# Kernel optimization log

Measured on AMD Instinct MI355X. Metric: run time of the kernel, lower is better.

## Reference

```python
"""Hybrid decoder trunk: DEPTH layers, each with four parallel causal token mixers plus a squared-ReLU MLP.

Each layer: h = RMSNorm(x); one combined projection of h gives q/k/v for four mixers
(stick-breaking attention, dilated sliding-window attention, forgetting attention,
differential attention), FoX forget logits and per-branch gate logits. Every branch output
(256 wide) is projected to D_MODEL, the branches are merged by per-channel sigmoid gates, and
one output projection is added to the residual. Then x += W_down relu(W_up RMSNorm(x))^2.
A final RMSNorm is applied. Input x: (BATCH, SEQ, D_MODEL) float32. Output: same shape.
"""
import math
import jax, jax.numpy as jnp
from jax import lax
import numpy as np

D_MODEL = 1024
BATCH = 8
SEQ = 2048
DEPTH = 2

HEAD_DIM = 64
BLOCK_Q = 128
N_SB_HEADS = 4
DIL_PATTERNS = ((128, 1), (512, 4), (2048, 16))
N_DIL_GROUPS = len(DIL_PATTERNS)
N_DIL_HEADS = 4
N_FOX_HEADS = 4
N_DIFF_HEADS = 4
DIFF_QK_DIM = HEAD_DIM // 2
N_BRANCH = 4
BRANCH_WIDTH = 4 * HEAD_DIM
D_FF = 4 * D_MODEL
RMS_EPS = 1e-6
N_ALIBI = N_DIL_GROUPS * N_DIL_HEADS + N_DIFF_HEADS

SB_W = N_SB_HEADS * HEAD_DIM
DIL_W = N_DIL_GROUPS * N_DIL_HEADS * HEAD_DIM
FOX_W = N_FOX_HEADS * HEAD_DIM
DIFF_QK_W = N_DIFF_HEADS * 2 * DIFF_QK_DIM
DIFF_V_W = N_DIFF_HEADS * HEAD_DIM
GATE_W = N_BRANCH * D_MODEL
SPLIT_SIZES = (SB_W,) * 3 + (DIL_W,) * 3 + (FOX_W,) * 3 + (N_FOX_HEADS,) + (DIFF_QK_W, DIFF_QK_W, DIFF_V_W) + (GATE_W,)
D_IN = sum(SPLIT_SIZES)
SPLIT_OFFSETS = tuple(sum(SPLIT_SIZES[:i + 1]) for i in range(len(SPLIT_SIZES) - 1))


def rms_norm(x, g):
    xf = x.astype(jnp.float32)
    y = xf * lax.rsqrt(jnp.mean(xf * xf, axis=-1, keepdims=True) + RMS_EPS)
    return (y * g.astype(jnp.float32)).astype(x.dtype)


def alibi_slopes():
    return jnp.asarray(2.0 ** (-8.0 * np.arange(1, N_ALIBI + 1) / N_ALIBI), dtype=jnp.float32)


def _stick_breaking(q_blk, k, v, dist):
    z = jnp.einsum('bqhd,bshd->bhqs', q_blk, k).astype(jnp.float32) * (HEAD_DIM ** -0.5)
    strict = dist > 0
    log_keep = jnp.where(strict, jax.nn.log_sigmoid(-z), 0.0)
    log_between = lax.cumsum(log_keep, axis=3, reverse=True) - log_keep
    a = jnp.where(strict, jnp.exp(jax.nn.log_sigmoid(z) + log_between), 0.0)
    return jnp.einsum('bhqs,bshd->bqhd', a.astype(v.dtype), v)


def _dilated(q_blk, k, v, t_idx, slopes):
    outs, lses = [], []
    for g, (window, dil) in enumerate(DIL_PATTERNS):
        dists = dil * jnp.arange(window // dil + 1)
        idx = t_idx[:, None] - dists[None, :]
        valid = idx >= 0
        idx = jnp.maximum(idx, 0)
        kg = jnp.take(k[:, :, g], idx, axis=1)
        vg = jnp.take(v[:, :, g], idx, axis=1)
        s = jnp.einsum('bqhd,bqnhd->bhqn', q_blk[:, :, g], kg).astype(jnp.float32) * (HEAD_DIM ** -0.5)
        s = s - slopes[g][:, None, None] * dists.astype(jnp.float32)
        s = jnp.where(valid, s, -jnp.inf)
        lse = jax.nn.logsumexp(s, axis=-1)
        p = jnp.exp(s - lse[..., None])
        outs.append(jnp.einsum('bhqn,bqnhd->bqhd', p.astype(v.dtype), vg))
        lses.append(lse)
    alpha = jax.nn.softmax(jnp.stack(lses, axis=0), axis=0)
    alpha = jnp.transpose(alpha, (0, 1, 3, 2))[..., None]
    return jnp.sum(alpha.astype(v.dtype) * jnp.stack(outs, axis=0), axis=0)


def _forgetting(q_blk, k, v, cum_blk, cum, dist):
    s = jnp.einsum('bqhd,bshd->bhqs', q_blk, k).astype(jnp.float32) * (HEAD_DIM ** -0.5)
    s = s + jnp.transpose(cum_blk, (0, 2, 1))[..., None] - jnp.transpose(cum, (0, 2, 1))[:, :, None, :]
    p = jax.nn.softmax(jnp.where(dist >= 0, s, -jnp.inf), axis=-1)
    return jnp.einsum('bhqs,bshd->bqhd', p.astype(v.dtype), v)


def _differential(q_blk, k, v, dist, slopes, lam):
    s = jnp.einsum('bqhcd,bshcd->bchqs', q_blk, k).astype(jnp.float32) * (DIFF_QK_DIM ** -0.5)
    s = s - slopes[:, None, None] * dist.astype(jnp.float32)
    p = jax.nn.softmax(jnp.where(dist >= 0, s, -jnp.inf), axis=-1)
    w = p[:, 0] - lam * p[:, 1]
    return jnp.einsum('bhqs,bshd->bqhd', w.astype(v.dtype), v)


def _token_mixers(h, w_in, b_forget, lam, diff_g, diff_out_scale, slopes_dil, slopes_diff):
    bsz, seq, _ = h.shape
    proj = h @ w_in
    (qa, ka, va, qb, kb, vb, qc, kc, vc, f_logit, qd, kd, vd, gate_logit) = jnp.split(proj, SPLIT_OFFSETS, axis=-1)
    qa, ka, va = (a.reshape(bsz, seq, N_SB_HEADS, HEAD_DIM) for a in (qa, ka, va))
    qb, kb, vb = (a.reshape(bsz, seq, N_DIL_GROUPS, N_DIL_HEADS, HEAD_DIM) for a in (qb, kb, vb))
    qc, kc, vc = (a.reshape(bsz, seq, N_FOX_HEADS, HEAD_DIM) for a in (qc, kc, vc))
    qd, kd = (a.reshape(bsz, seq, N_DIFF_HEADS, 2, DIFF_QK_DIM) for a in (qd, kd))
    vd = vd.reshape(bsz, seq, N_DIFF_HEADS, HEAD_DIM)
    log_f = jax.nn.log_sigmoid(f_logit.astype(jnp.float32) + b_forget.astype(jnp.float32))
    cum = jnp.cumsum(log_f, axis=1)
    s_idx = jnp.arange(seq)

    def block(q0):
        t_idx = q0 + jnp.arange(BLOCK_Q)
        dist = t_idx[:, None] - s_idx[None, :]
        sl = lambda a: lax.dynamic_slice_in_dim(a, q0, BLOCK_Q, axis=1)
        return (_stick_breaking(sl(qa), ka, va, dist),
                _dilated(sl(qb), kb, vb, t_idx, slopes_dil),
                _forgetting(sl(qc), kc, vc, sl(cum), cum, dist),
                _differential(sl(qd), kd, vd, dist, slopes_diff, lam))

    o_a, o_b, o_c, o_d = lax.map(block, jnp.arange(seq // BLOCK_Q) * BLOCK_Q)
    unblock = lambda o: jnp.moveaxis(o, 0, 1).reshape(bsz, seq, o.shape[3], o.shape[4])
    o_d = rms_norm(unblock(o_d), diff_g) * diff_out_scale
    ys = jnp.stack([unblock(o_a), unblock(o_b), unblock(o_c), o_d], axis=2)
    return ys.reshape(bsz, seq, N_BRANCH, BRANCH_WIDTH), gate_logit


def setup_inputs(seed: int = 0) -> dict:
    key = jax.random.key(seed)
    ks = jax.random.split(key, 16)
    nrm = lambda k, shape, scale: jax.random.normal(k, shape, jnp.float32) * scale
    return {
        'x': nrm(ks[0], (BATCH, SEQ, D_MODEL), 1.0),
        'mix_norm_g': 1.0 + nrm(ks[1], (DEPTH, D_MODEL), 0.05),
        'w_in': nrm(ks[2], (DEPTH, D_MODEL, D_IN), D_MODEL ** -0.5),
        'b_forget': jax.random.uniform(ks[3], (DEPTH, N_FOX_HEADS), jnp.float32, 1.0, 4.0),
        'lambda_q1': nrm(ks[4], (DEPTH, DIFF_QK_DIM), 0.1),
        'lambda_k1': nrm(ks[5], (DEPTH, DIFF_QK_DIM), 0.1),
        'lambda_q2': nrm(ks[6], (DEPTH, DIFF_QK_DIM), 0.1),
        'lambda_k2': nrm(ks[7], (DEPTH, DIFF_QK_DIM), 0.1),
        'diff_norm_g': 1.0 + nrm(ks[8], (DEPTH, HEAD_DIM), 0.05),
        'w_branch': nrm(ks[9], (DEPTH, N_BRANCH, BRANCH_WIDTH, D_MODEL), BRANCH_WIDTH ** -0.5),
        'w_out': nrm(ks[10], (DEPTH, D_MODEL, D_MODEL), D_MODEL ** -0.5),
        'mlp_norm_g': 1.0 + nrm(ks[11], (DEPTH, D_MODEL), 0.05),
        'w_up': nrm(ks[12], (DEPTH, D_MODEL, D_FF), D_MODEL ** -0.5),
        'w_down': nrm(ks[13], (DEPTH, D_FF, D_MODEL), D_FF ** -0.5),
        'final_norm_g': 1.0 + nrm(ks[14], (D_MODEL,), 0.05),
    }


def reference(x, mix_norm_g, w_in, b_forget, lambda_q1, lambda_k1, lambda_q2, lambda_k2, diff_norm_g, w_branch, w_out, mlp_norm_g, w_up, w_down, final_norm_g):
    bsz, seq, _ = x.shape
    slopes = alibi_slopes()
    n0, n1 = N_DIL_HEADS, N_DIL_HEADS + N_DIFF_HEADS
    slopes_dil = jnp.stack([slopes[:n0], slopes[n1:n1 + N_DIL_HEADS], slopes[n1 + N_DIL_HEADS:]], axis=0)
    slopes_diff = slopes[n0:n1]
    for l in range(DEPTH):
        lambda_init = 0.8 - 0.6 * math.exp(-0.3 * l)
        lam = (jnp.exp(jnp.sum(lambda_q1[l].astype(jnp.float32) * lambda_k1[l].astype(jnp.float32)))
               - jnp.exp(jnp.sum(lambda_q2[l].astype(jnp.float32) * lambda_k2[l].astype(jnp.float32))) + lambda_init)
        h = rms_norm(x, mix_norm_g[l])
        ys, gate_logit = _token_mixers(h, w_in[l], b_forget[l], lam, diff_norm_g[l], 1.0 - lambda_init, slopes_dil, slopes_diff)
        branch = jnp.einsum('bsnc,ncd->bsnd', ys, w_branch[l])
        gates = jax.nn.sigmoid(gate_logit.reshape(bsz, seq, N_BRANCH, D_MODEL))
        x = x + jnp.sum(gates * branch, axis=2) @ w_out[l]
        h = rms_norm(x, mlp_norm_g[l])
        x = x + jnp.square(jax.nn.relu(h @ w_up[l])) @ w_down[l]
    return rms_norm(x, final_norm_g)
```

## Files before the change

kernel.hip:

```cpp
#include <hip/hip_runtime.h>
#include <hip/hip_cooperative_groups.h>
#include <cstdio>
#include <cstdint>
namespace cg = cooperative_groups;

#define LAS __attribute__((address_space(3)))
typedef unsigned short bf16_t;
typedef short bf16x8 __attribute__((ext_vector_type(8)));
typedef float f32x4 __attribute__((ext_vector_type(4)));
typedef float f32x16 __attribute__((ext_vector_type(16)));
typedef unsigned u32x4 __attribute__((ext_vector_type(4)));
typedef unsigned u32x2 __attribute__((ext_vector_type(2)));
typedef float f32x2_t __attribute__((ext_vector_type(2)));
typedef __bf16 bf16x2_t __attribute__((ext_vector_type(2)));

constexpr int DM = 1024, BATCH = 8, SEQ = 2048, DEPTH = 2, TOK = BATCH * SEQ, DFF = 4096, DIN = 8708;
constexpr int HT = TOK / 2;
constexpr int NPROJ = 35 * 256;
constexpr int LDQK = 12 * 256;
constexpr float LOG2E = 1.4426950408889634f, LN2 = 0.6931471805599453f;
constexpr float RMS_EPS = 1e-6f;

constexpr size_t MiB = 1u << 20;
constexpr size_t WS_CTL = 0, CTL_BYTES = 65536;
constexpr int CW_BAR = 4096;
constexpr size_t WS_SSQ = 1 * MiB;
constexpr size_t WS_WIN = 2 * MiB;
constexpr size_t WS_WUP = WS_WIN, WS_WDN = WS_WIN + 8 * MiB;
constexpr size_t WS_WB = 20 * MiB;
constexpr size_t WS_WOUT = 24 * MiB;
constexpr size_t WS_XB = 26 * MiB;
constexpr size_t WS_MERGED = 58 * MiB;
constexpr size_t WS_YS = 90 * MiB;
constexpr size_t WS_DILO = 106 * MiB;
constexpr size_t WS_LSE = 118 * MiB;
constexpr size_t WS_FL = 119 * MiB;
constexpr size_t WS_QK = 120 * MiB;
constexpr size_t WS_VT = 168 * MiB;
constexpr size_t WS_GATE = 192 * MiB;
constexpr size_t WS_HMLP = 120 * MiB;
constexpr size_t WS_END = 256 * MiB;

constexpr int LDS_BYTES = 147456;
constexpr int NWAVES = 8;

__device__ __forceinline__ unsigned cvtpk(float lo, float hi) { f32x2_t v = {lo, hi}; bf16x2_t b = __builtin_convertvector(v, bf16x2_t); return __builtin_bit_cast(unsigned, b); }
__device__ __forceinline__ float bflo(unsigned w) { return __uint_as_float(w << 16); }
__device__ __forceinline__ float bfhi(unsigned w) { return __uint_as_float(w & 0xffff0000u); }
__device__ __forceinline__ float ex2(float x) { return __builtin_amdgcn_exp2f(x); }
__device__ __forceinline__ float lg2(float x) { return __builtin_amdgcn_logf(x); }
__device__ __forceinline__ float x32_sum(float v) { auto r = __builtin_amdgcn_permlane32_swap(__float_as_uint(v), __float_as_uint(v), false, false); return __uint_as_float(r[0]) + __uint_as_float(r[1]); }
__device__ __forceinline__ float x32_max(float v) { auto r = __builtin_amdgcn_permlane32_swap(__float_as_uint(v), __float_as_uint(v), false, false); return fmaxf(__uint_as_float(r[0]), __uint_as_float(r[1])); }
__device__ __forceinline__ float x32_partner(float v, int hi) { auto r = __builtin_amdgcn_permlane32_swap(__float_as_uint(v), __float_as_uint(v), false, false); return hi ? __uint_as_float(r[0]) : __uint_as_float(r[1]); }
template <int X> __device__ __forceinline__ float swz_xor(float v) { return __uint_as_float((unsigned)__builtin_amdgcn_ds_swizzle((int)__float_as_uint(v), (X << 10) | 0x1f)); }
__device__ __forceinline__ float x16_sum(float v) { return v + swz_xor<16>(v); }
__device__ __forceinline__ float wave_sum(float v) { v += swz_xor<1>(v); v += swz_xor<2>(v); v += swz_xor<4>(v); v += swz_xor<8>(v); v += swz_xor<16>(v); return x32_sum(v); }

namespace pg8 {
constexpr int BM = 256, BK = 64, HALF = 128, HTB = HALF * BK * 2, STAGE_BYTES = 8 * HTB, NXCD = 8, WGM = 8;
__host__ __device__ __forceinline__ int lds_byte(int r, int c) { const int st = (r >> 4) * 2 + (c >> 5), rr = r & 15, cc = c & 31, ob = rr * 64 + cc * 2; return st * 1024 + (ob ^ (((ob >> 9) & 1) << 5)); }
__host__ __device__ __forceinline__ void stage_rc(int b, int& R, int& C) { const int st = b / 1024, sb = b % 1024, swz = sb ^ (((sb >> 9) & 1) << 5); R = (st >> 1) * 16 + swz / 64; C = (st & 1) * 32 + (swz % 64) / 2; }
__host__ __device__ __forceinline__ int perm32(int rho) { const int n = rho >> 4, i = rho & 15; return 8 * (i >> 2) + 4 * n + (i & 3); }

struct Unit { int pm, pn, aux; };
struct Gemm { const bf16_t* A; const bf16_t* Bt; int lda, ldb, K; long a_aux, b_aux; };

struct StaticOrder {
    int nM, nN, nwg, G, c;
    __device__ void init(int M, int N, int G_, int c_) { nM = M / BM; nN = N / BM; nwg = nM * nN; G = G_; c = c_; }
// ... 292 lines not shown
        *(u32x4*)(row + 256 * bj) = o; *(u32x4*)(row + 256 * (1 - bj)) = zero; }
    asm volatile("s_waitcnt lgkmcnt(0)" ::: "memory");
}

#define MFMA32(a, b, c) __builtin_amdgcn_mfma_f32_32x32x16_bf16((a), (b), (c), 0, 0, 0)
__device__ __forceinline__ bf16x8 ld16(const bf16_t* p) { return *(const bf16x8*)p; }
__device__ __forceinline__ bf16x8 pack8(const f32x16& s, int b) { u32x4 w; w.x = cvtpk(s[b], s[b + 1]); w.y = cvtpk(s[b + 2], s[b + 3]); w.z = cvtpk(s[b + 4], s[b + 5]); w.w = cvtpk(s[b + 6], s[b + 7]); return __builtin_bit_cast(bf16x8, w); }
__device__ __forceinline__ int crow(int r, int hi) { return (r & 3) + 8 * (r >> 2) + 4 * hi; }
__device__ __forceinline__ void store_o(bf16_t* orow, const f32x16& o0, const f32x16& o1, int hi) {
#pragma unroll
    for (int g = 0; g < 4; ++g) {
        u32x2 a; a.x = cvtpk(o0[4 * g], o0[4 * g + 1]); a.y = cvtpk(o0[4 * g + 2], o0[4 * g + 3]); *(u32x2*)(orow + 8 * g + 4 * hi) = a;
        u32x2 b; b.x = cvtpk(o1[4 * g], o1[4 * g + 1]); b.y = cvtpk(o1[4 * g + 2], o1[4 * g + 3]); *(u32x2*)(orow + 32 + 8 * g + 4 * hi) = b; }
}

struct KFrag { bf16x8 k[4]; };
struct VFrag { bf16x8 v[4]; };
__device__ __forceinline__ void k_load(KFrag& f, const bf16_t* Ks, int kb, int r32, int hi) {
    const bf16_t* kp = Ks + (size_t)(kb * 32 + r32) * LDQK + hi * 8;
#pragma unroll
    for (int ds = 0; ds < 4; ++ds) f.k[ds] = ld16(kp + ds * 16);
}
__device__ __forceinline__ void v_load(VFrag& f, const bf16_t* VTs, int kb, int r32, int hi) {
    const bf16_t* vp = VTs + (size_t)r32 * SEQ + kb * 32 + hi * 8;
    f.v[0] = ld16(vp); f.v[1] = ld16(vp + 16); f.v[2] = ld16(vp + 32 * SEQ); f.v[3] = ld16(vp + 32 * SEQ + 16);
}
__device__ __forceinline__ void q_load(bf16x8 (&qf)[4], const bf16_t* Qs, int qb, int r32, int hi) {
    const bf16_t* qp = Qs + (size_t)(qb * 32 + r32) * LDQK + hi * 8;
#pragma unroll
    for (int ds = 0; ds < 4; ++ds) qf[ds] = ld16(qp + ds * 16);
}

template <int MODE>
__device__ __forceinline__ void sm_unit(const bf16_t* Qs, const bf16_t* Ks, const bf16_t* VTs, int qb, int kb_lo, float slope2, const LAS float* cl,
                                        f32x16& o0, f32x16& o1, float& m_out, float& l_out, int lane) {
    const int r32 = lane & 31, hi = lane >> 5;
    constexpr float SC2 = 0.125f * LOG2E;
    bf16x8 qf[4]; q_load(qf, Qs, qb, r32, hi);
    KFrag nx; k_load(nx, Ks, qb, r32, hi);
    float m = -INFINITY, l = 0.f;
#pragma unroll
    for (int i = 0; i < 16; ++i) { o0[i] = 0.f; o1[i] = 0.f; }
    for (int kb = qb; kb >= kb_lo; --kb) {
        const KFrag cu = nx; VFrag cv; v_load(cv, VTs, kb, r32, hi);
        if (kb > kb_lo) k_load(nx, Ks, kb - 1, r32, hi);
        f32x16 s;
#pragma unroll
        for (int i = 0; i < 16; ++i) s[i] = 0.f;
#pragma unroll
        for (int ds = 0; ds < 4; ++ds) s = MFMA32(cu.k[ds], qf[ds], s);
        const int d0 = (qb - kb) * 32 + r32;
        if (MODE == 0) {
#pragma unroll
            for (int r = 0; r < 16; ++r) { const float v = s[r] * SC2 + cl[33 * kb + crow(r, hi)]; s[r] = (crow(r, hi) <= d0) ? v : -INFINITY; }
        } else {
#pragma unroll
            for (int r = 0; r < 16; ++r) { const int dist = d0 - crow(r, hi); const float v = s[r] * SC2 - slope2 * (float)dist; s[r] = ((unsigned)dist <= 128u) ? v : -INFINITY; }
        }
        float mt = fmaxf(fmaxf(s[0], s[1]), fmaxf(s[2], s[3]));
#pragma unroll
        for (int r = 4; r < 16; r += 4) mt = fmaxf(mt, fmaxf(fmaxf(s[r], s[r + 1]), fmaxf(s[r + 2], s[r + 3])));
        mt = x32_max(mt);
        const float mn = fmaxf(m, mt), alpha = ex2(m - mn);
        float ps = 0.f;
#pragma unroll
        for (int r = 0; r < 16; ++r) { const float p = ex2(s[r] - mn); s[r] = p; ps += p; }
        l = l * alpha + ps; m = mn;
#pragma unroll
        for (int i = 0; i < 16; ++i) { o0[i] *= alpha; o1[i] *= alpha; }
        const bf16x8 pf0 = pack8(s, 0), pf1 = pack8(s, 8);
        o0 = MFMA32(cv.v[0], pf0, o0); o0 = MFMA32(cv.v[1], pf1, o0); o1 = MFMA32(cv.v[2], pf0, o1); o1 = MFMA32(cv.v[3], pf1, o1);
    }
    l = x32_sum(l);
    m_out = m; l_out = l;
}

__device__ __forceinline__ void diff_unit(const bf16_t* Qs, const bf16_t* Ks, const bf16_t* VTs, int qb, float slope2, float lam, f32x16& r0, f32x16& r1, int lane) {
    const int r32 = lane & 31, hi = lane >> 5;
    constexpr float SC2 = 0.17677669529663687f * LOG2E;
    bf16x8 qf[4]; q_load(qf, Qs, qb, r32, hi);
    KFrag nx; k_load(nx, Ks, qb, r32, hi);
    float m[2] = {-INFINITY, -INFINITY}, l[2] = {0.f, 0.f};
    f32x16 o[2][2];
#pragma unroll
    for (int i = 0; i < 16; ++i) { o[0][0][i] = 0.f; o[0][1][i] = 0.f; o[1][0][i] = 0.f; o[1][1][i] = 0.f; }
    for (int kb = qb; kb >= 0; --kb) {
        const KFrag cu = nx; VFrag cv; v_load(cv, VTs, kb, r32, hi);
        if (kb > 0) k_load(nx, Ks, kb - 1, r32, hi);
        const int d0 = (qb - kb) * 32 + r32;
#pragma unroll
        for (int c = 0; c < 2; ++c) {
            f32x16 s;
#pragma unroll
            for (int i = 0; i < 16; ++i) s[i] = 0.f;
            s = MFMA32(cu.k[2 * c], qf[2 * c], s); s = MFMA32(cu.k[2 * c + 1], qf[2 * c + 1], s);
#pragma unroll
            for (int r = 0; r < 16; ++r) { const int dist = d0 - crow(r, hi); const float v = s[r] * SC2 - slope2 * (float)dist; s[r] = (dist >= 0) ? v : -INFINITY; }
            float mt = fmaxf(fmaxf(s[0], s[1]), fmaxf(s[2], s[3]));
#pragma unroll
            for (int r = 4; r < 16; r += 4) mt = fmaxf(mt, fmaxf(fmaxf(s[r], s[r + 1]), fmaxf(s[r + 2], s[r + 3])));
            mt = x32_max(mt);
            const float mn = fmaxf(m[c], mt), alpha = ex2(m[c] - mn);
            float ps = 0.f;
#pragma unroll
            for (int r = 0; r < 16; ++r) { const float p = ex2(s[r] - mn); s[r] = p; ps += p; }
            l[c] = l[c] * alpha + ps; m[c] = mn;
#pragma unroll
            for (int i = 0; i < 16; ++i) { o[c][0][i] *= alpha; o[c][1][i] *= alpha; }
            const bf16x8 pf0 = pack8(s, 0), pf1 = pack8(s, 8);
            o[c][0] = MFMA32(cv.v[0], pf0, o[c][0]); o[c][0] = MFMA32(cv.v[1], pf1, o[c][0]); o[c][1] = MFMA32(cv.v[2], pf0, o[c][1]); o[c][1] = MFMA32(cv.v[3], pf1, o[c][1]);
        }
    }
    l[0] = x32_sum(l[0]); l[1] = x32_sum(l[1]);
    const float i0 = 1.0f / l[0], i1 = lam / l[1];
#pragma unroll
    for (int i = 0; i < 16; ++i) { r0[i] = o[0][0][i] * i0 - o[1][0][i] * i1; r1[i] = o[0][1][i] * i0 - o[1][1][i] * i1; }
}

__device__ __forceinline__ void sb_unit(const bf16_t* Qs, const bf16_t* Ks, const bf16_t* VTs, int qb, f32x16& o0, f32x16& o1, int lane) {
    const int r32 = lane & 31, hi = lane >> 5;
    constexpr float SC2 = 0.125f * LOG2E;
    bf16x8 qf[4]; q_load(qf, Qs, qb, r32, hi);
    KFrag nx; k_load(nx, Ks, qb, r32, hi);
    float R = 0.f;
#pragma unroll
    for (int i = 0; i < 16; ++i) { o0[i] = 0.f; o1[i] = 0.f; }
    for (int kb = qb; kb >= 0; --kb) {
        const KFrag cu = nx; VFrag cv; v_load(cv, VTs, kb, r32, hi);
        if (kb > 0) k_load(nx, Ks, kb - 1, r32, hi);
        f32x16 s;
#pragma unroll
        for (int i = 0; i < 16; ++i) s[i] = 0.f;
#pragma unroll
        for (int ds = 0; ds < 4; ++ds) s = MFMA32(cu.k[ds], qf[ds], s);
        float lk[16], ls[16];
        const int d0 = (qb - kb) * 32 + r32;
#pragma unroll
        for (int r = 0; r < 16; ++r) { const float z2 = s[r] * SC2; const float sp = fmaxf(z2, 0.f) + lg2(1.0f + ex2(-fabsf(z2))); const bool valid = crow(r, hi) < d0; lk[r] = valid ? -sp : 0.f; ls[r] = valid ? (z2 - sp) : -INFINITY; }
        float e[16], tq[4], pq[4];
#pragma unroll
        for (int g = 0; g < 4; ++g) { e[4 * g + 3] = 0.f; e[4 * g + 2] = lk[4 * g + 3]; e[4 * g + 1] = e[4 * g + 2] + lk[4 * g + 2]; e[4 * g] = e[4 * g + 1] + lk[4 * g + 1]; tq[g] = e[4 * g] + lk[4 * g]; }
#pragma unroll
        for (int g = 0; g < 4; ++g) pq[g] = x32_partner(tq[g], hi);
        float cs[4]; cs[3] = 0.f; cs[2] = tq[3] + pq[3]; cs[1] = cs[2] + (tq[2] + pq[2]); cs[0] = cs[1] + (tq[1] + pq[1]);
        const float total = cs[0] + (tq[0] + pq[0]);
#pragma unroll
        for (int g = 0; g < 4; ++g) { const float later = R + cs[g] + (hi == 0 ? pq[g] : 0.f);
#pragma unroll
            for (int i = 0; i < 4; ++i) s[4 * g + i] = ex2(ls[4 * g + i] + e[4 * g + i] + later); }
// ... 114 lines not shown
    }

    for (int layer = 0; layer < DEPTH; ++layer) {
        for (int rep = 0; rep < REP_CONV; ++rep) {
            PHASE_VARS();
            bf16_t* WIN = (bf16_t*)(ws + WS_WIN); bf16_t* WB = (bf16_t*)(ws + WS_WB); bf16_t* WOUT = (bf16_t*)(ws + WS_WOUT);
            const float* w_in = PP->w_in + (size_t)layer * DM * DIN; const float* mg = PP->mix_g + (size_t)layer * DM;
            const float* wb = PP->w_branch + (size_t)layer * 4 * 256 * DM; const float* wo = PP->w_out + (size_t)layer * DM * DM;
            constexpr int I_IN = (DM / 64) * (NPROJ / 32), I_B = (256 / 64) * (DM / 32), I_O = (DM / 64) * (DM / 32);
            for (int it = gw; it < I_IN + 4 * I_B + I_O; it += NGW) {
                int r = it;
                if (r < I_IN) { transpose_item<1>(w_in, DM, NPROJ, DIN, mg, WIN, scr, r, lane); continue; } r -= I_IN;
                if (r < 4 * I_B) { const int n = r / I_B; branch_item(wb + (size_t)n * 256 * DM, n, WB, scr, r % I_B, lane); continue; } r -= 4 * I_B;
                transpose_item<0>(wo, DM, DM, DM, nullptr, WOUT, scr, r, lane);
            }
        }
        if (layer == 0) grid.sync(); else GSYNC();

        for (int half = 0; half < 2; ++half) {
#ifndef NO_P1
            for (int rep = 0; rep < REP_P1; ++rep) {
                PHASE_VARS();
                const int rb = half * HT;
                pg8::Gemm g{(const bf16_t*)(ws + WS_XB) + (size_t)rb * DM, (const bf16_t*)(ws + WS_WIN), DM, DM, DM, 0, 0};
                pg8::StaticOrder S; S.init(HT, NPROJ, G, bx);
                pg8::EpiProj E{(const float*)(ws + WS_SSQ), rb, (bf16_t*)(ws + WS_QK), (bf16_t*)(ws + WS_VT), (float*)(ws + WS_FL), (bf16_t*)(ws + WS_GATE)};
                pg8::gemm_phase<pg8::EpiProj, pg8::StaticOrder, true>(lds, g, S, E);
            }
#endif
            GSYNC();
#ifndef NO_P2
            for (int rep = 0; rep < REP_P2; ++rep) {
                PHASE_VARS();
                const float lam_init = (layer == 0) ? 0.2f : 0.35550906759093115f;
                unsigned* ctr = (unsigned*)(ws + WS_CTL) + 64 * (1 + layer * 2 + half + 4 * rep);
                const int r32 = lane & 31, hi = lane >> 5;
                float lam;
                { const float a = (lane < 32) ? PP->lq1[layer * 32 + lane] * PP->lk1[layer * 32 + lane] : 0.f, b = (lane < 32) ? PP->lq2[layer * 32 + lane] * PP->lk2[layer * 32 + lane] : 0.f;
                  lam = __expf(wave_sum(a)) - __expf(wave_sum(b)) + lam_init; }
                for (;;) {
                    int idx = 0; if (lane == 0) idx = (int)atomicAdd(ctr, 1u); idx = __builtin_amdgcn_readfirstlane(idx);
                    if (idx >= 6144) break;
                    KParamsPtr PU = OPQ_PP(); unsigned char* wsu = PU->ws;
                    bf16_t* YS = (bf16_t*)(wsu + WS_YS); bf16_t* DILO = (bf16_t*)(wsu + WS_DILO); float* LSE = (float*)(wsu + WS_LSE); const float* FL = (const float*)(wsu + WS_FL);
                    const bf16_t* QK = (const bf16_t*)(wsu + WS_QK); const bf16_t* VT = (const bf16_t*)(wsu + WS_VT);
                    if (idx < 3072) {
                        int qb, type, bh;
                        if (idx < 2048) { qb = 63 - (idx >> 5); type = 1 + ((idx >> 4) & 1); bh = idx & 15; } else { const int i1 = idx - 2048; qb = 63 - (i1 >> 4); type = 0; bh = i1 & 15; }
                        const int b = bh >> 2, h = bh & 3;
                        const size_t rowb = (size_t)b * SEQ;
                        const int t = qb * 32 + r32;
                        if (type == 0) {
                            f32x16 o0, o1;
                            sb_unit(QK + rowb * LDQK + 0 * 256 + h * 64, QK + rowb * LDQK + 1 * 256 + h * 64, VT + ((size_t)(b * 24 + h) * 64) * SEQ, qb, o0, o1, lane);
                            store_o(YS + (rowb + t) * DM + 0 * 256 + h * 64, o0, o1, hi);
                        } else if (type == 1) {
                            const float slope = exp2f(-8.0f * (float)(5 + h) / 16.0f);
                            f32x16 r0, r1;
                            diff_unit(QK + rowb * LDQK + 10 * 256 + h * 64, QK + rowb * LDQK + 11 * 256 + h * 64, VT + ((size_t)(b * 24 + 20 + h) * 64) * SEQ, qb, slope * LOG2E, lam, r0, r1, lane);
                            float ss = 0.f;
#pragma unroll
                            for (int i = 0; i < 16; ++i) ss += r0[i] * r0[i] + r1[i] * r1[i];
                            ss = x32_sum(ss);
                            const float rn = __builtin_amdgcn_rsqf(ss * (1.0f / 64.0f) + RMS_EPS) * (1.0f - lam_init);
                            const float* dg = PP->diff_g + layer * 64;
#pragma unroll
                            for (int i = 0; i < 16; ++i) { const int d = crow(i, hi); r0[i] *= rn * dg[d]; r1[i] *= rn * dg[32 + d]; }
                            store_o(YS + (rowb + t) * DM + 3 * 256 + h * 64, r0, r1, hi);
                        } else {
                            LAS float* cl = scr;
                            const float bf = PP->b_forget[layer * 4 + h];
                            float run = 0.f;
                            if (lane <= qb) {
                                const float* fp = FL + (rowb + 32 * lane) * 4 + h;
#pragma unroll 8
                                for (int i = 0; i < 32; ++i) { const float y = fp[4 * i] + bf; const float lf = fminf(y, 0.f) - __logf(1.0f + __expf(-fabsf(y))); run += lf; cl[33 * lane + i] = run; }
                            }
                            float incl = run;
#pragma unroll
                            for (int o = 1; o < 64; o <<= 1) { const float tt = __uint_as_float((unsigned)__builtin_amdgcn_ds_bpermute((lane - o) << 2, (int)__float_as_uint(incl))); if (lane >= o) incl += tt; }
                            const float excl = incl - run;
                            if (lane <= qb) {
#pragma unroll 8
                                for (int i = 0; i < 32; ++i) cl[33 * lane + i] = -(cl[33 * lane + i] + excl) * LOG2E;
                            }
                            asm volatile("s_waitcnt lgkmcnt(0)" ::: "memory");
                            f32x16 o0, o1; float m, l;
                            sm_unit<0>(QK + rowb * LDQK + 8 * 256 + h * 64, QK + rowb * LDQK + 9 * 256 + h * 64, VT + ((size_t)(b * 24 + 16 + h) * 64) * SEQ, qb, 0, 0.f, cl, o0, o1, m, l, lane);
                            const float inv = 1.0f / l;
#pragma unroll
                            for (int i = 0; i < 16; ++i) { o0[i] *= inv; o1[i] *= inv; }
                            store_o(YS + (rowb + t) * DM + 2 * 256 + h * 64, o0, o1, hi);
                            asm volatile("s_waitcnt lgkmcnt(0)" ::: "memory");
                        }
                    } else {
                        const int i2 = idx - 3072, j = i2 & 63, gh = (i2 >> 6) % 12, b = i2 / 768, gI = gh >> 2, h = gh & 3;
                        const int rsh = 2 * gI, r = 1 << rsh, sl = SEQ >> rsh, nubsh = 6 - rsh, rho = j >> nubsh, ub = j & ((1 << nubsh) - 1);
                        const int sidx = (gI == 0) ? h : (gI == 1 ? 8 + h : 12 + h);
                        const float slope = exp2f(-8.0f * (float)(sidx + 1) / 16.0f);
                        const size_t rowb = (size_t)b * SEQ + (size_t)rho * sl;
                        f32x16 o0, o1; float m, l;
                        const int kb_lo = (ub - 4 > 0) ? ub - 4 : 0;
                        sm_unit<1>(QK + rowb * LDQK + (2 + gI) * 256 + h * 64, QK + rowb * LDQK + (5 + gI) * 256 + h * 64,
                                   VT + ((size_t)(b * 24 + 4 + 4 * gI + h) * 64) * SEQ + (size_t)rho * sl, ub, kb_lo, slope * (float)r * LOG2E, nullptr, o0, o1, m, l, lane);
                        const float inv = 1.0f / l;
#pragma unroll
                        for (int i = 0; i < 16; ++i) { o0[i] *= inv; o1[i] *= inv; }
                        const int u = ub * 32 + r32; const size_t tok = (size_t)b * SEQ + (size_t)u * r + rho;
                        store_o(DILO + tok * 768 + gI * 256 + h * 64, o0, o1, hi);
                        if (hi == 0) LSE[tok * 12 + gI * 4 + h] = (m + lg2(l)) * LN2;
                    }
                }
            }
#endif
            GSYNC();
            {
                PHASE_VARS();
                bf16_t* YS = (bf16_t*)(ws + WS_YS); const bf16_t* DILO = (const bf16_t*)(ws + WS_DILO); const float* LSE = (const float*)(ws + WS_LSE);
                for (int row = gw; row < HT; row += NGW) {
                    const int h = lane >> 4;
                    const float l0 = LSE[(size_t)row * 12 + h], l1 = LSE[(size_t)row * 12 + 4 + h], l2 = LSE[(size_t)row * 12 + 8 + h];
                    const float mx = fmaxf(l0, fmaxf(l1, l2)); const float e0 = __expf(l0 - mx), e1 = __expf(l1 - mx), e2 = __expf(l2 - mx); const float inv = 1.0f / (e0 + e1 + e2);
                    const u32x2 a = *(const u32x2*)(DILO + (size_t)row * 768 + 4 * lane), b = *(const u32x2*)(DILO + (size_t)row * 768 + 256 + 4 * lane), c = *(const u32x2*)(DILO + (size_t)row * 768 + 512 + 4 * lane);
                    const float w0 = e0 * inv, w1 = e1 * inv, w2 = e2 * inv;
                    u32x2 o; o.x = cvtpk(w0 * bflo(a.x) + w1 * bflo(b.x) + w2 * bflo(c.x), w0 * bfhi(a.x) + w1 * bfhi(b.x) + w2 * bfhi(c.x));
                    o.y = cvtpk(w0 * bflo(a.y) + w1 * bflo(b.y) + w2 * bflo(c.y), w0 * bfhi(a.y) + w1 * bfhi(b.y) + w2 * bfhi(c.y));
                    *(u32x2*)(YS + (size_t)row * DM + 256 + 4 * lane) = o;
                }
            }
            GSYNC();
#ifndef NO_P3
            for (int rep = 0; rep < REP_P3; ++rep) {
                PHASE_VARS();
                pg8::Gemm g{(const bf16_t*)(ws + WS_YS), (const bf16_t*)(ws + WS_WB), DM, 512, 512, 512 * 2, (long)8 * 256 * 512 * 2};
                pg8::BranchOrder S{bx, G};
                pg8::EpiBranch E{(const bf16_t*)(ws + WS_GATE), (bf16_t*)(ws + WS_MERGED), half * HT};
                pg8::gemm_phase<pg8::EpiBranch, pg8::BranchOrder, false>(lds, g, S, E);
            }
#endif
            GSYNC();
        }
#ifndef NO_P4
        for (int rep = 0; rep < REP_CONV; ++rep) {
            PHASE_VARS();
            bf16_t* WUP = (bf16_t*)(ws + WS_WUP); bf16_t* WDN = (bf16_t*)(ws + WS_WDN);
            const float* wu = PP->w_up + (size_t)layer * DM * DFF; const float* wd = PP->w_down + (size_t)layer * DFF * DM; const float* mg = PP->mlp_g + (size_t)layer * DM;
            constexpr int I_U = (DM / 64) * (DFF / 32), I_D = (DFF / 64) * (DM / 32);
            for (int it = gw; it < I_U + I_D; it += NGW) {
                if (it < I_U) transpose_item<0>(wu, DM, DFF, DFF, mg, WUP, scr, it, lane);
                else transpose_item<0>(wd, DFF, DM, DM, nullptr, WDN, scr, it - I_U, lane);
            }
            __syncthreads();
        }
        {
            PHASE_VARS();
            pg8::Gemm g{(const bf16_t*)(ws + WS_MERGED), (const bf16_t*)(ws + WS_WOUT), DM, DM, DM, 0, 0};
            pg8::StaticOrder S; S.init(TOK, DM, G, bx);
            pg8::EpiResid E{PP->out, (bf16_t*)(ws + WS_XB), (float*)(ws + WS_SSQ)};
            pg8::gemm_phase<pg8::EpiResid, pg8::StaticOrder, false>(lds, g, S, E);
        }
// ... 17 lines not shown
            pg8::EpiResid E{PP->out, (bf16_t*)(ws + WS_XB), (float*)(ws + WS_SSQ)};
            pg8::gemm_phase<pg8::EpiResid, pg8::StaticOrder, false>(lds, g, S, E);
        }
#endif
        GSYNC();
    }
    {
        PHASE_VARS();
        float* X = PP->out;
        for (int row = gw; row < TOK; row += NGW) {
            f32x4* xo = (f32x4*)(X + (size_t)row * DM) + lane; const f32x4* gp = (const f32x4*)PP->final_g + lane;
            f32x4 v[4]; float s = 0.f;
#pragma unroll
            for (int j = 0; j < 4; ++j) { v[j] = xo[64 * j]; s += (v[j][0] * v[j][0] + v[j][1] * v[j][1]) + (v[j][2] * v[j][2] + v[j][3] * v[j][3]); }
            const float rstd = __builtin_amdgcn_rsqf(wave_sum(s) * (1.0f / DM) + RMS_EPS);
#pragma unroll
            for (int j = 0; j < 4; ++j) xo[64 * j] = v[j] * rstd * gp[64 * j];
        }
    }
}

extern "C" void kernel_launch(void* const* d_in, const int* in_sizes, int n_in, void* d_out, int out_size, void* d_ws, size_t ws_size, hipStream_t stream) {
    static int grid = 0;
    if (grid == 0) {
        if (n_in != 15 || in_sizes[0] != TOK * DM || out_size != TOK * DM || ws_size < WS_END) { fprintf(stderr, "kernel_launch: unexpected shapes / workspace (n_in %d, ws %zu)\n", n_in, ws_size); grid = -1; return; }
        int dev = 0, cus = 0, per_cu = 0;
        hipGetDevice(&dev); hipDeviceGetAttribute(&cus, hipDeviceAttributeMultiprocessorCount, dev);
        hipFuncSetAttribute((const void*)fwd_mega, hipFuncAttributeMaxDynamicSharedMemorySize, LDS_BYTES);
        hipOccupancyMaxActiveBlocksPerMultiprocessor(&per_cu, (const void*)fwd_mega, NWAVES * 64, LDS_BYTES);
        (void)hipGetLastError();
        if (per_cu < 1) per_cu = 1;
        grid = cus;
        if (grid > 256) grid = 256;
    }
    if (grid < 0) return;
    hipMemsetAsync((char*)d_ws + WS_CTL, 0, CTL_BYTES, stream);
    Params p{};
    p.x = (const float*)d_in[0]; p.mix_g = (const float*)d_in[1]; p.w_in = (const float*)d_in[2]; p.b_forget = (const float*)d_in[3];
    p.lq1 = (const float*)d_in[4]; p.lk1 = (const float*)d_in[5]; p.lq2 = (const float*)d_in[6]; p.lk2 = (const float*)d_in[7];
    p.diff_g = (const float*)d_in[8]; p.w_branch = (const float*)d_in[9]; p.w_out = (const float*)d_in[10]; p.mlp_g = (const float*)d_in[11];
    p.w_up = (const float*)d_in[12]; p.w_down = (const float*)d_in[13]; p.final_g = (const float*)d_in[14];
    p.out = (float*)d_out; p.ws = (unsigned char*)d_ws;
    void* args[] = {&p};
    hipError_t e = hipLaunchCooperativeKernel((const void*)fwd_mega, dim3(grid), dim3(NWAVES * 64), args, LDS_BYTES, stream);
    if (e != hipSuccess) fprintf(stderr, "cooperative launch failed: %s (grid %d)\n", hipGetErrorString(e), grid);
}
```

Before: 2.342 ms.

## Split long causal attention rows into key chunks with per-XCD work queues

Long-query-block forgetting and differential attention work items are split into two key-range chunks. Each chunk stores partial outputs and log-sum-exp values, and the merge phase combines them. The differential attention is also decomposed into two independent softmax units on the generic sm_unit path, with the lambda subtraction and RMS norm moved into the merge phase. Work is distributed through eight per-XCD atomic counters so that co-located blocks share K/V data in cache. This is meant to improve load balance and tail latency, at the cost of extra scratch traffic, a heavier merge pass, and a requirement that the grid be a multiple of 8.

Measured after the change: 2.251 ms. 3.9% less time.

```diff
diff --git a/kernel.hip b/kernel.hip
--- a/kernel.hip
+++ b/kernel.hip
@@ -34,7 +34,8 @@
 constexpr size_t WS_YS = 90 * MiB;
 constexpr size_t WS_DILO = 106 * MiB;
 constexpr size_t WS_LSE = 118 * MiB;
-constexpr size_t WS_FL = 119 * MiB;
+constexpr size_t WS_LSE2 = 118 * MiB + 512 * 1024;
+constexpr size_t WS_FL = 119 * MiB + 512 * 1024;
 constexpr size_t WS_QK = 120 * MiB;
 constexpr size_t WS_VT = 168 * MiB;
 constexpr size_t WS_GATE = 192 * MiB;
@@ -393,30 +394,45 @@
 }
 
 template <int MODE>
-__device__ __forceinline__ void sm_unit(const bf16_t* Qs, const bf16_t* Ks, const bf16_t* VTs, int qb, int kb_lo, float slope2, const LAS float* cl,
+__device__ __forceinline__ void sm_unit(const bf16_t* Qs, const bf16_t* Ks, const bf16_t* VTs, int qb, int kb_hi, int kb_lo, float slope2, const LAS float* cl,
                                         f32x16& o0, f32x16& o1, float& m_out, float& l_out, int lane) {
     const int r32 = lane & 31, hi = lane >> 5;
-    constexpr float SC2 = 0.125f * LOG2E;
-    bf16x8 qf[4]; q_load(qf, Qs, qb, r32, hi);
-    KFrag nx; k_load(nx, Ks, qb, r32, hi);
+    constexpr int NDS = (MODE == 2) ? 2 : 4;
+    constexpr float SC2 = ((MODE == 2) ? 0.17677669529663687f : 0.125f) * LOG2E;
+    bf16x8 qf[NDS];
+    { const bf16_t* qp = Qs + (size_t)(qb * 32 + r32) * LDQK + hi * 8;
+#pragma unroll
+      for (int ds = 0; ds < NDS; ++ds) qf[ds] = ld16(qp + ds * 16); }
+    bf16x8 nk[NDS];
+    { const bf16_t* kp = Ks + (size_t)(kb_hi * 32 + r32) * LDQK + hi * 8;
+#pragma unroll
+      for (int ds = 0; ds < NDS; ++ds) nk[ds] = ld16(kp + ds * 16); }
     float m = -INFINITY, l = 0.f;
 #pragma unroll
     for (int i = 0; i < 16; ++i) { o0[i] = 0.f; o1[i] = 0.f; }
-    for (int kb = qb; kb >= kb_lo; --kb) {
-        const KFrag cu = nx; VFrag cv; v_load(cv, VTs, kb, r32, hi);
-        if (kb > kb_lo) k_load(nx, Ks, kb - 1, r32, hi);
+    for (int kb = kb_hi; kb >= kb_lo; --kb) {
+        bf16x8 ck[NDS];
+#pragma unroll
+        for (int ds = 0; ds < NDS; ++ds) ck[ds] = nk[ds];
+        VFrag cv; v_load(cv, VTs, kb, r32, hi);
+        if (kb > kb_lo) { const bf16_t* kp = Ks + (size_t)((kb - 1) * 32 + r32) * LDQK + hi * 8;
+#pragma unroll
+            for (int ds = 0; ds < NDS; ++ds) nk[ds] = ld16(kp + ds * 16); }
         f32x16 s;
 #pragma unroll
         for (int i = 0; i < 16; ++i) s[i] = 0.f;
 #pragma unroll
-        for (int ds = 0; ds < 4; ++ds) s = MFMA32(cu.k[ds], qf[ds], s);
+        for (int ds = 0; ds < NDS; ++ds) s = MFMA32(ck[ds], qf[ds], s);
         const int d0 = (qb - kb) * 32 + r32;
         if (MODE == 0) {
 #pragma unroll
             for (int r = 0; r < 16; ++r) { const float v = s[r] * SC2 + cl[33 * kb + crow(r, hi)]; s[r] = (crow(r, hi) <= d0) ? v : -INFINITY; }
+        } else if (MODE == 1) {
+#pragma unroll
+            for (int r = 0; r < 16; ++r) { const int dist = d0 - crow(r, hi); const float v = s[r] * SC2 - slope2 * (float)dist; s[r] = ((unsigned)dist <= 128u) ? v : -INFINITY; }
         } else {
 #pragma unroll
-            for (int r = 0; r < 16; ++r) { const int dist = d0 - crow(r, hi); const float v = s[r] * SC2 - slope2 * (float)dist; s[r] = ((unsigned)dist <= 128u) ? v : -INFINITY; }
+            for (int r = 0; r < 16; ++r) { const int dist = d0 - crow(r, hi); const float v = s[r] * SC2 - slope2 * (float)dist; s[r] = (dist >= 0) ? v : -INFINITY; }
         }
         float mt = fmaxf(fmaxf(s[0], s[1]), fmaxf(s[2], s[3]));
 #pragma unroll
@@ -434,48 +450,6 @@
     }
     l = x32_sum(l);
     m_out = m; l_out = l;
-}
-
-__device__ __forceinline__ void diff_unit(const bf16_t* Qs, const bf16_t* Ks, const bf16_t* VTs, int qb, float slope2, float lam, f32x16& r0, f32x16& r1, int lane) {
-    const int r32 = lane & 31, hi = lane >> 5;
-    constexpr float SC2 = 0.17677669529663687f * LOG2E;
-    bf16x8 qf[4]; q_load(qf, Qs, qb, r32, hi);
-    KFrag nx; k_load(nx, Ks, qb, r32, hi);
-    float m[2] = {-INFINITY, -INFINITY}, l[2] = {0.f, 0.f};
-    f32x16 o[2][2];
-#pragma unroll
-    for (int i = 0; i < 16; ++i) { o[0][0][i] = 0.f; o[0][1][i] = 0.f; o[1][0][i] = 0.f; o[1][1][i] = 0.f; }
-    for (int kb = qb; kb >= 0; --kb) {
-        const KFrag cu = nx; VFrag cv; v_load(cv, VTs, kb, r32, hi);
-        if (kb > 0) k_load(nx, Ks, kb - 1, r32, hi);
-        const int d0 = (qb - kb) * 32 + r32;
-#pragma unroll
-        for (int c = 0; c < 2; ++c) {
-            f32x16 s;
-#pragma unroll
-            for (int i = 0; i < 16; ++i) s[i] = 0.f;
-            s = MFMA32(cu.k[2 * c], qf[2 * c], s); s = MFMA32(cu.k[2 * c + 1], qf[2 * c + 1], s);
-#pragma unroll
-            for (int r = 0; r < 16; ++r) { const int dist = d0 - crow(r, hi); const float v = s[r] * SC2 - slope2 * (float)dist; s[r] = (dist >= 0) ? v : -INFINITY; }
-            float mt = fmaxf(fmaxf(s[0], s[1]), fmaxf(s[2], s[3]));
-#pragma unroll
-            for (int r = 4; r < 16; r += 4) mt = fmaxf(mt, fmaxf(fmaxf(s[r], s[r + 1]), fmaxf(s[r + 2], s[r + 3])));
-            mt = x32_max(mt);
-            const float mn = fmaxf(m[c], mt), alpha = ex2(m[c] - mn);
-            float ps = 0.f;
-#pragma unroll
-            for (int r = 0; r < 16; ++r) { const float p = ex2(s[r] - mn); s[r] = p; ps += p; }
-            l[c] = l[c] * alpha + ps; m[c] = mn;
-#pragma unroll
-            for (int i = 0; i < 16; ++i) { o[c][0][i] *= alpha; o[c][1][i] *= alpha; }
-            const bf16x8 pf0 = pack8(s, 0), pf1 = pack8(s, 8);
-            o[c][0] = MFMA32(cv.v[0], pf0, o[c][0]); o[c][0] = MFMA32(cv.v[1], pf1, o[c][0]); o[c][1] = MFMA32(cv.v[2], pf0, o[c][1]); o[c][1] = MFMA32(cv.v[3], pf1, o[c][1]);
-        }
-    }
-    l[0] = x32_sum(l[0]); l[1] = x32_sum(l[1]);
-    const float i0 = 1.0f / l[0], i1 = lam / l[1];
-#pragma unroll
-    for (int i = 0; i < 16; ++i) { r0[i] = o[0][0][i] * i0 - o[1][0][i] * i1; r1[i] = o[0][1][i] * i0 - o[1][1][i] * i1; }
 }
 
 __device__ __forceinline__ void sb_unit(const bf16_t* Qs, const bf16_t* Ks, const bf16_t* VTs, int qb, f32x16& o0, f32x16& o1, int lane) {
@@ -656,46 +630,34 @@
 #ifndef NO_P2
             for (int rep = 0; rep < REP_P2; ++rep) {
                 PHASE_VARS();
-                const float lam_init = (layer == 0) ? 0.2f : 0.35550906759093115f;
-                unsigned* ctr = (unsigned*)(ws + WS_CTL) + 64 * (1 + layer * 2 + half + 4 * rep);
+                unsigned* ctr = (unsigned*)(ws + WS_CTL) + 64 + 512 * (layer * 2 + half + 4 * rep);
                 const int r32 = lane & 31, hi = lane >> 5;
-                float lam;
-                { const float a = (lane < 32) ? PP->lq1[layer * 32 + lane] * PP->lk1[layer * 32 + lane] : 0.f, b = (lane < 32) ? PP->lq2[layer * 32 + lane] * PP->lk2[layer * 32 + lane] : 0.f;
-                  lam = __expf(wave_sum(a)) - __expf(wave_sum(b)) + lam_init; }
+                const int xq = bx & 7;
+                ctr += 64 * xq;
                 for (;;) {
-                    int idx = 0; if (lane == 0) idx = (int)atomicAdd(ctr, 1u); idx = __builtin_amdgcn_readfirstlane(idx);
-                    if (idx >= 6144) break;
+                    int li = 0; if (lane == 0) li = (int)atomicAdd(ctr, 1u); li = __builtin_amdgcn_readfirstlane(li);
+                    if (li >= 1088) break;
+                    int idx;
+                    if (li < 576) { const int hl = li / 96, row = li - hl * 96; idx = row * 48 + (xq + 8 * hl); }
+                    else if (li < 704) { const int i = li - 576; idx = 4608 + ((63 - (i & 63)) << 4) + (xq + 8 * (i >> 6)); }
+                    else { const int i = li - 704; idx = 5632 + (xq + 8 * (i >> 6)) * 64 + (i & 63); }
                     KParamsPtr PU = OPQ_PP(); unsigned char* wsu = PU->ws;
                     bf16_t* YS = (bf16_t*)(wsu + WS_YS); bf16_t* DILO = (bf16_t*)(wsu + WS_DILO); float* LSE = (float*)(wsu + WS_LSE); const float* FL = (const float*)(wsu + WS_FL);
                     const bf16_t* QK = (const bf16_t*)(wsu + WS_QK); const bf16_t* VT = (const bf16_t*)(wsu + WS_VT);
-                    if (idx < 3072) {
-                        int qb, type, bh;
-                        if (idx < 2048) { qb = 63 - (idx >> 5); type = 1 + ((idx >> 4) & 1); bh = idx & 15; } else { const int i1 = idx - 2048; qb = 63 - (i1 >> 4); type = 0; bh = i1 & 15; }
-                        const int b = bh >> 2, h = bh & 3;
-                        const size_t rowb = (size_t)b * SEQ;
-                        const int t = qb * 32 + r32;
-                        if (type == 0) {
-                            f32x16 o0, o1;
-                            sb_unit(QK + rowb * LDQK + 0 * 256 + h * 64, QK + rowb * LDQK + 1 * 256 + h * 64, VT + ((size_t)(b * 24 + h) * 64) * SEQ, qb, o0, o1, lane);
-                            store_o(YS + (rowb + t) * DM + 0 * 256 + h * 64, o0, o1, hi);
-                        } else if (type == 1) {
-                            const float slope = exp2f(-8.0f * (float)(5 + h) / 16.0f);
-                            f32x16 r0, r1;
-                            diff_unit(QK + rowb * LDQK + 10 * 256 + h * 64, QK + rowb * LDQK + 11 * 256 + h * 64, VT + ((size_t)(b * 24 + 20 + h) * 64) * SEQ, qb, slope * LOG2E, lam, r0, r1, lane);
-                            float ss = 0.f;
-#pragma unroll
-                            for (int i = 0; i < 16; ++i) ss += r0[i] * r0[i] + r1[i] * r1[i];
-                            ss = x32_sum(ss);
-                            const float rn = __builtin_amdgcn_rsqf(ss * (1.0f / 64.0f) + RMS_EPS) * (1.0f - lam_init);
-                            const float* dg = PP->diff_g + layer * 64;
-#pragma unroll
-                            for (int i = 0; i < 16; ++i) { const int d = crow(i, hi); r0[i] *= rn * dg[d]; r1[i] *= rn * dg[32 + d]; }
-                            store_o(YS + (rowb + t) * DM + 3 * 256 + h * 64, r0, r1, hi);
-                        } else {
+                    if (idx < 4608) {
+                        const int j = idx / 48, e = idx - j * 48, type3 = e >> 4, bh = e & 15, b = bh >> 2, h = bh & 3;
+                        int qb, chunk; if (j < 64) { qb = 63 - (j >> 1); chunk = j & 1; } else { qb = 95 - j; chunk = 0; }
+                        int kb_lo = 0, kb_hi = qb;
+                        if (qb >= 32) { const int ks = (qb + 1) >> 1; if (chunk == 0) kb_hi = ks - 1; else kb_lo = ks; }
+                        const size_t rowb = (size_t)b * SEQ; const int t = qb * 32 + r32;
+                        bf16_t* SCRB = (bf16_t*)(wsu + WS_MERGED) + (size_t)(half * HT) * DM;
+                        float* LSE2 = (float*)(wsu + WS_LSE2);
+                        f32x16 o0, o1; float m, l; bf16_t* dst; int slot;
+                        if (type3 == 2) {
                             LAS float* cl = scr;
                             const float bf = PP->b_forget[layer * 4 + h];
                             float run = 0.f;
-                            if (lane <= qb) {
+                            if (lane <= kb_hi) {
                                 const float* fp = FL + (rowb + 32 * lane) * 4 + h;
 #pragma unroll 8
                                 for (int i = 0; i < 32; ++i) { const float y = fp[4 * i] + bf; const float lf = fminf(y, 0.f) - __logf(1.0f + __expf(-fabsf(y))); run += lf; cl[33 * lane + i] = run; }
@@ -704,21 +666,33 @@
 #pragma unroll
                             for (int o = 1; o < 64; o <<= 1) { const float tt = __uint_as_float((unsigned)__builtin_amdgcn_ds_bpermute((lane - o) << 2, (int)__float_as_uint(incl))); if (lane >= o) incl += tt; }
                             const float excl = incl - run;
-                            if (lane <= qb) {
+                            if (lane <= kb_hi) {
 #pragma unroll 8
                                 for (int i = 0; i < 32; ++i) cl[33 * lane + i] = -(cl[33 * lane + i] + excl) * LOG2E;
                             }
                             asm volatile("s_waitcnt lgkmcnt(0)" ::: "memory");
-                            f32x16 o0, o1; float m, l;
-                            sm_unit<0>(QK + rowb * LDQK + 8 * 256 + h * 64, QK + rowb * LDQK + 9 * 256 + h * 64, VT + ((size_t)(b * 24 + 16 + h) * 64) * SEQ, qb, 0, 0.f, cl, o0, o1, m, l, lane);
-                            const float inv = 1.0f / l;
-#pragma unroll
-                            for (int i = 0; i < 16; ++i) { o0[i] *= inv; o1[i] *= inv; }
-                            store_o(YS + (rowb + t) * DM + 2 * 256 + h * 64, o0, o1, hi);
+                            sm_unit<0>(QK + rowb * LDQK + 8 * 256 + h * 64, QK + rowb * LDQK + 9 * 256 + h * 64, VT + ((size_t)(b * 24 + 16 + h) * 64) * SEQ, qb, kb_hi, kb_lo, 0.f, cl, o0, o1, m, l, lane);
                             asm volatile("s_waitcnt lgkmcnt(0)" ::: "memory");
+                            slot = chunk; dst = chunk ? SCRB + (rowb + t) * 256 + h * 64 : YS + (rowb + t) * DM + 512 + h * 64;
+                        } else {
+                            const float slope = exp2f(-8.0f * (float)(5 + h) / 16.0f);
+                            sm_unit<2>(QK + rowb * LDQK + 10 * 256 + h * 64 + type3 * 32, QK + rowb * LDQK + 11 * 256 + h * 64 + type3 * 32, VT + ((size_t)(b * 24 + 20 + h) * 64) * SEQ, qb, kb_hi, kb_lo, slope * LOG2E, nullptr, o0, o1, m, l, lane);
+                            slot = 2 + 2 * type3 + chunk;
+                            dst = (type3 == 0 && chunk == 0) ? YS + (rowb + t) * DM + 768 + h * 64 : SCRB + (size_t)(2 * type3 + chunk) * HT * 256 + (rowb + t) * 256 + h * 64;
                         }
+                        const float inv = 1.0f / l;
+#pragma unroll
+                        for (int i = 0; i < 16; ++i) { o0[i] *= inv; o1[i] *= inv; }
+                        store_o(dst, o0, o1, hi);
+                        if (hi == 0) LSE2[(rowb + t) * 24 + h * 6 + slot] = m + lg2(l);
+                    } else if (idx < 5632) {
+                        const int i1 = idx - 4608, qb = 63 - (i1 >> 4), bh = i1 & 15, b = bh >> 2, h = bh & 3;
+                        const size_t rowb = (size_t)b * SEQ; const int t = qb * 32 + r32;
+                        f32x16 o0, o1;
+                        sb_unit(QK + rowb * LDQK + 0 * 256 + h * 64, QK + rowb * LDQK + 1 * 256 + h * 64, VT + ((size_t)(b * 24 + h) * 64) * SEQ, qb, o0, o1, lane);
+                        store_o(YS + (rowb + t) * DM + 0 * 256 + h * 64, o0, o1, hi);
                     } else {
-                        const int i2 = idx - 3072, j = i2 & 63, gh = (i2 >> 6) % 12, b = i2 / 768, gI = gh >> 2, h = gh & 3;
+                        const int i2 = idx - 5632, j = i2 & 63, gh = (i2 >> 6) % 12, b = i2 / 768, gI = gh >> 2, h = gh & 3;
                         const int rsh = 2 * gI, r = 1 << rsh, sl = SEQ >> rsh, nubsh = 6 - rsh, rho = j >> nubsh, ub = j & ((1 << nubsh) - 1);
                         const int sidx = (gI == 0) ? h : (gI == 1 ? 8 + h : 12 + h);
                         const float slope = exp2f(-8.0f * (float)(sidx + 1) / 16.0f);
@@ -726,7 +700,7 @@
                         f32x16 o0, o1; float m, l;
                         const int kb_lo = (ub - 4 > 0) ? ub - 4 : 0;
                         sm_unit<1>(QK + rowb * LDQK + (2 + gI) * 256 + h * 64, QK + rowb * LDQK + (5 + gI) * 256 + h * 64,
-                                   VT + ((size_t)(b * 24 + 4 + 4 * gI + h) * 64) * SEQ + (size_t)rho * sl, ub, kb_lo, slope * (float)r * LOG2E, nullptr, o0, o1, m, l, lane);
+                                   VT + ((size_t)(b * 24 + 4 + 4 * gI + h) * 64) * SEQ + (size_t)rho * sl, ub, ub, kb_lo, slope * (float)r * LOG2E, nullptr, o0, o1, m, l, lane);
                         const float inv = 1.0f / l;
 #pragma unroll
                         for (int i = 0; i < 16; ++i) { o0[i] *= inv; o1[i] *= inv; }
@@ -740,16 +714,48 @@
             GSYNC();
             {
                 PHASE_VARS();
+                const float lam_init = (layer == 0) ? 0.2f : 0.35550906759093115f;
+                float lam;
+                { const float a = (lane < 32) ? PP->lq1[layer * 32 + lane] * PP->lk1[layer * 32 + lane] : 0.f, b = (lane < 32) ? PP->lq2[layer * 32 + lane] * PP->lk2[layer * 32 + lane] : 0.f;
+                  lam = __expf(wave_sum(a)) - __expf(wave_sum(b)) + lam_init; }
                 bf16_t* YS = (bf16_t*)(ws + WS_YS); const bf16_t* DILO = (const bf16_t*)(ws + WS_DILO); const float* LSE = (const float*)(ws + WS_LSE);
+                const bf16_t* SCRB = (const bf16_t*)(ws + WS_MERGED) + (size_t)(half * HT) * DM; const float* LSE2 = (const float*)(ws + WS_LSE2);
+                const int h = lane >> 4, dq = (lane & 15) * 4;
+                const f32x4 dgv = *(const f32x4*)(PP->diff_g + layer * 64 + dq);
                 for (int row = gw; row < HT; row += NGW) {
-                    const int h = lane >> 4;
-                    const float l0 = LSE[(size_t)row * 12 + h], l1 = LSE[(size_t)row * 12 + 4 + h], l2 = LSE[(size_t)row * 12 + 8 + h];
-                    const float mx = fmaxf(l0, fmaxf(l1, l2)); const float e0 = __expf(l0 - mx), e1 = __expf(l1 - mx), e2 = __expf(l2 - mx); const float inv = 1.0f / (e0 + e1 + e2);
-                    const u32x2 a = *(const u32x2*)(DILO + (size_t)row * 768 + 4 * lane), b = *(const u32x2*)(DILO + (size_t)row * 768 + 256 + 4 * lane), c = *(const u32x2*)(DILO + (size_t)row * 768 + 512 + 4 * lane);
-                    const float w0 = e0 * inv, w1 = e1 * inv, w2 = e2 * inv;
-                    u32x2 o; o.x = cvtpk(w0 * bflo(a.x) + w1 * bflo(b.x) + w2 * bflo(c.x), w0 * bfhi(a.x) + w1 * bfhi(b.x) + w2 * bfhi(c.x));
-                    o.y = cvtpk(w0 * bflo(a.y) + w1 * bflo(b.y) + w2 * bflo(c.y), w0 * bfhi(a.y) + w1 * bfhi(b.y) + w2 * bfhi(c.y));
-                    *(u32x2*)(YS + (size_t)row * DM + 256 + 4 * lane) = o;
+                    const bool split = ((row & (SEQ - 1)) >> 5) >= 32;
+                    {
+                        const float l0 = LSE[(size_t)row * 12 + h], l1 = LSE[(size_t)row * 12 + 4 + h], l2 = LSE[(size_t)row * 12 + 8 + h];
+                        const float mx = fmaxf(l0, fmaxf(l1, l2)); const float e0 = __expf(l0 - mx), e1 = __expf(l1 - mx), e2 = __expf(l2 - mx); const float inv = 1.0f / (e0 + e1 + e2);
+                        const u32x2 a = *(const u32x2*)(DILO + (size_t)row * 768 + 4 * lane), b = *(const u32x2*)(DILO + (size_t)row * 768 + 256 + 4 * lane), c = *(const u32x2*)(DILO + (size_t)row * 768 + 512 + 4 * lane);
+                        const float w0 = e0 * inv, w1 = e1 * inv, w2 = e2 * inv;
+                        u32x2 o; o.x = cvtpk(w0 * bflo(a.x) + w1 * bflo(b.x) + w2 * bflo(c.x), w0 * bfhi(a.x) + w1 * bfhi(b.x) + w2 * bfhi(c.x));
+                        o.y = cvtpk(w0 * bflo(a.y) + w1 * bflo(b.y) + w2 * bflo(c.y), w0 * bfhi(a.y) + w1 * bfhi(b.y) + w2 * bfhi(c.y));
+                        *(u32x2*)(YS + (size_t)row * DM + 256 + 4 * lane) = o;
+                    }
+                    const float* ls = LSE2 + (size_t)row * 24 + h * 6;
+                    const u32x2 f0 = *(const u32x2*)(YS + (size_t)row * DM + 512 + 4 * lane), a0 = *(const u32x2*)(YS + (size_t)row * DM + 768 + 4 * lane);
+                    const u32x2 b0 = *(const u32x2*)(SCRB + (size_t)2 * HT * 256 + (size_t)row * 256 + 4 * lane);
+                    float fv[4] = {bflo(f0.x), bfhi(f0.x), bflo(f0.y), bfhi(f0.y)}, av[4] = {bflo(a0.x), bfhi(a0.x), bflo(a0.y), bfhi(a0.y)}, bv[4] = {bflo(b0.x), bfhi(b0.x), bflo(b0.y), bfhi(b0.y)};
+                    if (split) {
+                        const u32x2 f1 = *(const u32x2*)(SCRB + (size_t)row * 256 + 4 * lane), a1 = *(const u32x2*)(SCRB + (size_t)1 * HT * 256 + (size_t)row * 256 + 4 * lane), b1 = *(const u32x2*)(SCRB + (size_t)3 * HT * 256 + (size_t)row * 256 + 4 * lane);
+                        const float lf0 = ls[0], lf1 = ls[1], la0 = ls[2], la1 = ls[3], lb0 = ls[4], lb1 = ls[5];
+                        { const float mx = fmaxf(lf0, lf1), e0 = ex2(lf0 - mx), e1 = ex2(lf1 - mx), inv = 1.0f / (e0 + e1), w0 = e0 * inv, w1 = e1 * inv;
+                          fv[0] = w0 * fv[0] + w1 * bflo(f1.x); fv[1] = w0 * fv[1] + w1 * bfhi(f1.x); fv[2] = w0 * fv[2] + w1 * bflo(f1.y); fv[3] = w0 * fv[3] + w1 * bfhi(f1.y); }
+                        { const float mx = fmaxf(la0, la1), e0 = ex2(la0 - mx), e1 = ex2(la1 - mx), inv = 1.0f / (e0 + e1), w0 = e0 * inv, w1 = e1 * inv;
+                          av[0] = w0 * av[0] + w1 * bflo(a1.x); av[1] = w0 * av[1] + w1 * bfhi(a1.x); av[2] = w0 * av[2] + w1 * bflo(a1.y); av[3] = w0 * av[3] + w1 * bfhi(a1.y); }
+                        { const float mx = fmaxf(lb0, lb1), e0 = ex2(lb0 - mx), e1 = ex2(lb1 - mx), inv = 1.0f / (e0 + e1), w0 = e0 * inv, w1 = e1 * inv;
+                          bv[0] = w0 * bv[0] + w1 * bflo(b1.x); bv[1] = w0 * bv[1] + w1 * bfhi(b1.x); bv[2] = w0 * bv[2] + w1 * bflo(b1.y); bv[3] = w0 * bv[3] + w1 * bfhi(b1.y); }
+                        u32x2 fo; fo.x = cvtpk(fv[0], fv[1]); fo.y = cvtpk(fv[2], fv[3]);
+                        *(u32x2*)(YS + (size_t)row * DM + 512 + 4 * lane) = fo;
+                    }
+                    float dv[4]; float ss = 0.f;
+#pragma unroll
+                    for (int i = 0; i < 4; ++i) { dv[i] = av[i] - lam * bv[i]; ss += dv[i] * dv[i]; }
+                    ss += swz_xor<1>(ss); ss += swz_xor<2>(ss); ss += swz_xor<4>(ss); ss += swz_xor<8>(ss);
+                    const float rn = __builtin_amdgcn_rsqf(ss * (1.0f / 64.0f) + RMS_EPS) * (1.0f - lam_init);
+                    u32x2 dout; dout.x = cvtpk(dv[0] * rn * dgv[0], dv[1] * rn * dgv[1]); dout.y = cvtpk(dv[2] * rn * dgv[2], dv[3] * rn * dgv[3]);
+                    *(u32x2*)(YS + (size_t)row * DM + 768 + 4 * lane) = dout;
                 }
             }
             GSYNC();
@@ -833,6 +839,7 @@
         if (per_cu < 1) per_cu = 1;
         grid = cus;
         if (grid > 256) grid = 256;
+        if (grid % 8 != 0) { fprintf(stderr, "kernel_launch: the per-XCD work queues need a grid that is a multiple of 8 (got %d)\n", grid); grid = -1; return; }
     }
     if (grid < 0) return;
     hipMemsetAsync((char*)d_ws + WS_CTL, 0, CTL_BYTES, stream);
```
